# Kernel tuning notes

Hardware: AMD Instinct MI355X
Metric: run time of the kernel (lower is better)

The kernel has to match this reference:

```python
import jax, jax.numpy as jnp
from jax import lax

D_MODEL = 1024
BATCH = 8
SEQ = 2048
DEPTH = 1
DEC_BATCH = 128
DEC_SEQ = 1

N_MEM = 256
RWKV_HEAD = 64
RWKV_HEADS = D_MODEL // RWKV_HEAD
RWKV_WIDTH = RWKV_HEADS * RWKV_HEAD
DECAY_LORA = 64
AAA_LORA = 64
GATE_LORA = 128
RWKV_PROJ = 3 * RWKV_WIDTH + DECAY_LORA + AAA_LORA + GATE_LORA
GN_EPS = 64e-5
LRU_WIDTH = D_MODEL
LRU_BLOCKS = 16
LRU_BLOCK = LRU_WIDTH // LRU_BLOCKS
CONV_WIDTH = 4
LRU_C = 8.0
N_BRANCH = 2
PROJ_WIDTH = RWKV_PROJ + 2 * LRU_WIDTH + N_BRANCH * D_MODEL
XA_HEADS = 4
XA_HEAD = D_MODEL // XA_HEADS
D_FF = 2816
DN_ALPHA = (2.0 * DEPTH) ** 0.25
DN_BETA = (8.0 * DEPTH) ** -0.25
LN_EPS = 1e-5


F32 = jnp.float32


def _layer_norm(x, g, b):
    xf = x.astype(F32)
    mu = jnp.mean(xf, axis=-1, keepdims=True)
    var = jnp.mean(jnp.square(xf - mu), axis=-1, keepdims=True)
    return ((xf - mu) * lax.rsqrt(var + LN_EPS) * g.astype(F32) + b.astype(F32)).astype(x.dtype)


def _swiglu(h, wi, wo):
    u = h @ wi
    gate, up = u[..., :D_FF], u[..., D_FF:]
    return (jax.nn.silu(gate) * up) @ wo


def _rwkv_scan(S0, r, w, k, v, kk, a):
    def step(S, inp):
        r_t, w_t, k_t, v_t, kk_t, a_t = inp
        sa = jnp.einsum('bhvk,bhk->bhv', S, -kk_t)
        S = S * w_t[:, :, None, :] + sa[..., None] * (kk_t * a_t)[:, :, None, :] + v_t[..., None] * k_t[:, :, None, :]
        y = jnp.einsum('bhvk,bhk->bhv', S, r_t)
        return S, y
    xs = tuple(jnp.moveaxis(t, 1, 0) for t in (r, w, k, v, kk, a))
    S, ys = lax.scan(step, S0, xs)
    return S, jnp.moveaxis(ys, 0, 1)


def _lin_combine(c1, c2):
    a1, b1 = c1
    a2, b2 = c2
    return a1 * a2, a2 * b1 + b2


def _mixer(h, S0, shift0, h0, buf0, P):
    B, T, _ = h.shape
    H, N = RWKV_HEADS, RWKV_HEAD
    proj = h @ P['w_in']
    p_rwkv = proj[..., :RWKV_PROJ]
    p_lru = proj[..., RWKV_PROJ:RWKV_PROJ + LRU_WIDTH]
    p_gelu = proj[..., RWKV_PROJ + LRU_WIDTH:RWKV_PROJ + 2 * LRU_WIDTH]
    p_gate = proj[..., RWKV_PROJ + 2 * LRU_WIDTH:]

    prev = jnp.concatenate([shift0[:, None].astype(p_rwkv.dtype), p_rwkv[:, :-1]], axis=1)
    xs = p_rwkv + (prev - p_rwkv) * P['shift_mu']
    W = RWKV_WIDTH
    r = xs[..., :W]
    k = xs[..., W:2 * W]
    v = xs[..., 2 * W:3 * W]
    xw = xs[..., 3 * W:3 * W + DECAY_LORA]
    xa = xs[..., 3 * W + DECAY_LORA:3 * W + DECAY_LORA + AAA_LORA]
    xg = xs[..., 3 * W + DECAY_LORA + AAA_LORA:]
    wlog = -jax.nn.softplus(-(P['decay_w0'] + jnp.tanh(xw) @ P['decay_w2']).astype(F32)) - 0.5
    decay = jnp.exp(-jnp.exp(wlog))
    a = jax.nn.sigmoid((P['aaa_a0'] + xa @ P['aaa_a2']).astype(F32))
    g = jax.nn.sigmoid(xg) @ P['gate_g2']
    rf, kf, vf = r.astype(F32), k.astype(F32), v.astype(F32)
    kk = (kf * P['k_k'].astype(F32)).reshape(B, T, H, N)
    kk = kk / jnp.maximum(jnp.sqrt(jnp.sum(kk * kk, axis=-1, keepdims=True)), 1e-12)
    kf = kf * (1.0 + (a - 1.0) * P['k_a'].astype(F32))
    hd = lambda t: t.reshape(B, T, H, N)
    rh, kh, vh = hd(rf), hd(kf), hd(vf)
    S_new, y = _rwkv_scan(S0.astype(F32), rh, hd(decay), kh, vh, kk, hd(a))
    ym = jnp.mean(y, axis=-1, keepdims=True)
    yv = jnp.mean(jnp.square(y - ym), axis=-1, keepdims=True)
    yn = ((y - ym) * lax.rsqrt(yv + GN_EPS)).reshape(B, T, W) * P['gn_g'].astype(F32) + P['gn_b'].astype(F32)
    bonus = (jnp.sum(rh * kh * P['r_k'].astype(F32), axis=-1, keepdims=True) * vh).reshape(B, T, W)
    rwkv_out = ((yn + bonus) * g.astype(F32)).astype(h.dtype)

    conv_in = jnp.concatenate([buf0.astype(p_lru.dtype), p_lru], axis=1)
    xc = P['conv_b'] + sum(P['conv_w'][j] * conv_in[:, j:j + T] for j in range(CONV_WIDTH))
    new_buf = conv_in[:, -(CONV_WIDTH - 1):]
    xcb = xc.reshape(B, T, LRU_BLOCKS, LRU_BLOCK)
    gr = jax.nn.sigmoid((jnp.einsum('btnc,ncd->btnd', xcb, P['lru_wr']).reshape(B, T, LRU_WIDTH) + P['lru_br']).astype(F32))
    gi = jax.nn.sigmoid((jnp.einsum('btnc,ncd->btnd', xcb, P['lru_wi']).reshape(B, T, LRU_WIDTH) + P['lru_bi']).astype(F32))
    log_a = -LRU_C * gr * jax.nn.softplus(-P['lru_lambda'].astype(F32))
    a_t = jnp.exp(log_a)
    b_t = jnp.sqrt(-jnp.expm1(2.0 * log_a)) * gi * xc.astype(F32)
    b_t = b_t.at[:, 0].add(a_t[:, 0] * h0.astype(F32))
    _, hs = lax.associative_scan(_lin_combine, (a_t, b_t), axis=1)
    lru_out = (hs * jax.nn.gelu(p_gelu.astype(F32))).astype(h.dtype)

    gates = jax.nn.sigmoid(p_gate).reshape(B, T, N_BRANCH, D_MODEL)
    merged = gates[:, :, 0] * rwkv_out + gates[:, :, 1] * lru_out
    out = merged @ P['w_mix_out']
    return out, S_new.astype(h.dtype), p_rwkv[:, -1], hs[:, -1].astype(h.dtype), new_buf


def _xattn(h, mk, mv, wq, wo):
    B, T, _ = h.shape
    q = (h @ wq).reshape(B, T, XA_HEADS, XA_HEAD)
    s = jnp.einsum('bthd,bmhd->bhtm', q, mk).astype(F32) * (XA_HEAD ** -0.5)
    p = jax.nn.softmax(s, axis=-1).astype(h.dtype)
    o = jnp.einsum('bhtm,bmhd->bthd', p, mv).reshape(B, T, D_MODEL)
    return o @ wo


def _layer(h, mk, mv, S0, shift0, h0, buf0, P):
    h = _layer_norm(DN_ALPHA * h + 0.5 * _swiglu(h, P['ffn1_wi'], P['ffn1_wo']), P['ln_g'][0], P['ln_b'][0])
    mix, S_new, shift_new, h_new, buf_new = _mixer(h, S0, shift0, h0, buf0, P)
    h = _layer_norm(DN_ALPHA * h + mix, P['ln_g'][1], P['ln_b'][1])
    h = _layer_norm(DN_ALPHA * h + _xattn(h, mk, mv, P['xa_wq'], P['xa_wo']), P['ln_g'][2], P['ln_b'][2])
    h = _layer_norm(DN_ALPHA * h + 0.5 * _swiglu(h, P['ffn2_wi'], P['ffn2_wo']), P['ln_g'][3], P['ln_b'][3])
    return h, S_new, shift_new, h_new, buf_new


def setup_inputs(seed: int = 0) -> dict:
    key = jax.random.key(seed)
    ks = iter(jax.random.split(key, 64))
    nrm = lambda shape, scale: jax.random.normal(next(ks), shape, F32) * scale
    uni = lambda shape, lo, hi: jax.random.uniform(next(ks), shape, F32, minval=lo, maxval=hi)
    L, D, W = DEPTH, D_MODEL, RWKV_WIDTH
    inv = lambda n: float(n) ** -0.5
    lam_s = uni((L, LRU_WIDTH), 0.9, 0.999) ** (1.0 / LRU_C)
    return {
        'x_prompt': nrm((BATCH, SEQ, D), 1.0),
        'x_sample': nrm((DEC_BATCH, DEC_SEQ, D), 1.0),
        'mem_prompt': nrm((BATCH, N_MEM, D), 1.0),
        'cache_mem_k': nrm((L, DEC_BATCH, N_MEM, XA_HEADS, XA_HEAD), 1.0),
        'cache_mem_v': nrm((L, DEC_BATCH, N_MEM, XA_HEADS, XA_HEAD), 1.0),
        'state_rwkv': nrm((L, DEC_BATCH, RWKV_HEADS, RWKV_HEAD, RWKV_HEAD), 0.5),
        'state_rwkv_shift': nrm((L, DEC_BATCH, RWKV_PROJ), 1.0),
        'state_lru': nrm((L, DEC_BATCH, LRU_WIDTH), 0.5),
        'state_conv': nrm((L, DEC_BATCH, CONV_WIDTH - 1, LRU_WIDTH), 1.0),
        'ln_g': 1.0 + nrm((L, 4, D), 0.02),
        'ln_b': nrm((L, 4, D), 0.02),
        'ffn1_wi': nrm((L, D, 2 * D_FF), inv(D)),
        'ffn1_wo': nrm((L, D_FF, D), inv(D_FF) * DN_BETA),
        'ffn2_wi': nrm((L, D, 2 * D_FF), inv(D)),
        'ffn2_wo': nrm((L, D_FF, D), inv(D_FF) * DN_BETA),
        'w_in': nrm((L, D, PROJ_WIDTH), inv(D)),
        'shift_mu': uni((L, RWKV_PROJ), 0.0, 1.0),
        'decay_w0': uni((L, W), -6.0, -1.0),
        'decay_w2': nrm((L, DECAY_LORA, W), 0.1 * inv(DECAY_LORA)),
        'aaa_a0': nrm((L, W), 0.1),
        'aaa_a2': nrm((L, AAA_LORA, W), 0.1 * inv(AAA_LORA)),
        'gate_g2': nrm((L, GATE_LORA, W), inv(GATE_LORA)),
        'k_k': 0.85 + nrm((L, W), 0.02),
        'k_a': 1.0 + nrm((L, W), 0.02),
        'r_k': nrm((L, RWKV_HEADS, RWKV_HEAD), 0.1),
        'gn_g': 1.0 + nrm((L, W), 0.02),
        'gn_b': nrm((L, W), 0.02),
        'conv_w': nrm((L, CONV_WIDTH, LRU_WIDTH), inv(CONV_WIDTH)),
        'conv_b': nrm((L, LRU_WIDTH), 0.02),
        'lru_wr': nrm((L, LRU_BLOCKS, LRU_BLOCK, LRU_BLOCK), inv(LRU_BLOCK)),
        'lru_br': nrm((L, LRU_WIDTH), 0.02),
        'lru_wi': nrm((L, LRU_BLOCKS, LRU_BLOCK, LRU_BLOCK), inv(LRU_BLOCK)),
        'lru_bi': nrm((L, LRU_WIDTH), 0.02),
        'lru_lambda': jnp.log(lam_s) - jnp.log1p(-lam_s),
        'w_mix_out': nrm((L, D, D), inv(D) * DN_BETA),
        'xa_wq': nrm((L, D, D), inv(D)),
        'xa_wk': nrm((L, D, D), inv(D)),
        'xa_wv': nrm((L, D, D), inv(D)),
        'xa_wo': nrm((L, D, D), inv(D) * DN_BETA),
    }


def reference(x_prompt, x_sample, mem_prompt, cache_mem_k, cache_mem_v, state_rwkv, state_rwkv_shift,
              state_lru, state_conv, ln_g, ln_b, ffn1_wi, ffn1_wo, ffn2_wi, ffn2_wo, w_in, shift_mu,
              decay_w0, decay_w2, aaa_a0, aaa_a2, gate_g2, k_k, k_a, r_k, gn_g, gn_b, conv_w, conv_b,
              lru_wr, lru_br, lru_wi, lru_bi, lru_lambda, w_mix_out, xa_wq, xa_wk, xa_wv, xa_wo):
    dt = x_prompt.dtype
    hp, hs = x_prompt, x_sample
    p_mk, p_mv, p_S, p_sh, p_h, p_cv = [], [], [], [], [], []
    s_S, s_sh, s_h, s_cv = [], [], [], []
    for l in range(DEPTH):
        P = dict(ln_g=ln_g[l], ln_b=ln_b[l], ffn1_wi=ffn1_wi[l], ffn1_wo=ffn1_wo[l], ffn2_wi=ffn2_wi[l],
                 ffn2_wo=ffn2_wo[l], w_in=w_in[l], shift_mu=shift_mu[l], decay_w0=decay_w0[l],
                 decay_w2=decay_w2[l], aaa_a0=aaa_a0[l], aaa_a2=aaa_a2[l], gate_g2=gate_g2[l], k_k=k_k[l],
                 k_a=k_a[l], r_k=r_k[l], gn_g=gn_g[l], gn_b=gn_b[l], conv_w=conv_w[l], conv_b=conv_b[l],
                 lru_wr=lru_wr[l], lru_br=lru_br[l], lru_wi=lru_wi[l], lru_bi=lru_bi[l],
                 lru_lambda=lru_lambda[l], w_mix_out=w_mix_out[l], xa_wq=xa_wq[l], xa_wo=xa_wo[l])
        mk = (mem_prompt @ xa_wk[l]).reshape(BATCH, N_MEM, XA_HEADS, XA_HEAD)
        mv = (mem_prompt @ xa_wv[l]).reshape(BATCH, N_MEM, XA_HEADS, XA_HEAD)
        hp, S1, sh1, h1, b1 = _layer(
            hp, mk, mv,
            jnp.zeros((BATCH, RWKV_HEADS, RWKV_HEAD, RWKV_HEAD), F32),
            jnp.zeros((BATCH, RWKV_PROJ), dt),
            jnp.zeros((BATCH, LRU_WIDTH), F32),
            jnp.zeros((BATCH, CONV_WIDTH - 1, LRU_WIDTH), dt), P)
        p_mk.append(mk); p_mv.append(mv); p_S.append(S1); p_sh.append(sh1); p_h.append(h1); p_cv.append(b1)
# ... rest of the reference not shown
```

## Files before the change

### kernel.hip

```cpp
#include <hip/hip_runtime.h>
#include <hip/hip_cooperative_groups.h>
#include <cstdio>
#include <cstdint>
namespace cg = cooperative_groups;

#define LAS __attribute__((address_space(3)))
typedef unsigned short bf16_t;
typedef short bf16x8 __attribute__((ext_vector_type(8)));
typedef float f32x4 __attribute__((ext_vector_type(4)));
typedef float f32x2 __attribute__((ext_vector_type(2)));
typedef unsigned u32x4 __attribute__((ext_vector_type(4)));
typedef unsigned u32x2 __attribute__((ext_vector_type(2)));

constexpr int D = 1024, T = 2048, NB = 8, MP = NB * T, NS = 128, MT = MP + NS, FF = 2816, RP = 3328, PW = 7424;
constexpr int NWAVES = 8, NTHR = 512;
constexpr float DN_ALPHA = 1.189207115002721f;
constexpr float LN_EPS = 1e-5f, GN_EPS = 64e-5f;

constexpr size_t MiB = 1u << 20;
constexpr size_t WS_WI = 1 * MiB, WS_WO = 12 * MiB, WS_WIN = 19 * MiB, WS_WMIX = 34 * MiB, WS_WQ = 36 * MiB, WS_WOX = 38 * MiB, WS_WKV = 40 * MiB,
                 WS_LORAT = 44 * MiB, WS_LRUT = 46 * MiB, WS_MEMB = 47 * MiB, WS_KB = 51 * MiB, WS_VT = 55 * MiB, WS_HB = 60 * MiB, WS_PRE = 93 * MiB,
                 WS_PR = 158 * MiB, WS_PL = 263 * MiB, WS_GG = 296 * MiB, WS_SG0 = 329 * MiB, WS_GI = 362 * MiB, WS_WD = 395 * MiB, WS_AA = 428 * MiB,
                 WS_G = 461 * MiB, WS_L = 494 * MiB, WS_END = 503 * MiB;
static_assert(WS_G - WS_AA == WS_AA - WS_WD, "WD/AA/G spacing");
static_assert((size_t)MT * RP * 2 <= 105 * MiB && (size_t)MT * D * 2 <= 33 * MiB && (size_t)MT * D * 4 <= 65 * MiB && (size_t)MT * 256 * 2 <= 9 * MiB, "ws map");
constexpr size_t O_YP = 0, O_YS = 16777216, O_PMK = 16908288, O_PMV = 19005440, O_PRWKV = 21102592, O_PSHIFT = 21626880, O_PLRU = 21653504,
                 O_PCONV = 21661696, O_SRWKV = 21686272, O_SSHIFT = 30074880, O_SLRU = 30500864, O_SCONV = 30631936, O_TOTAL = 31025152;

constexpr int LDS_BYTES = 139264;

typedef __bf16 bf16x2_t __attribute__((ext_vector_type(2)));
__device__ __forceinline__ unsigned cvt_pk_bf16(float lo, float hi) { const f32x2 v = {lo, hi}; return __builtin_bit_cast(unsigned, __builtin_convertvector(v, bf16x2_t)); }
__device__ __forceinline__ bf16_t f2bf(float f) { return (bf16_t)(cvt_pk_bf16(f, 0.f) & 0xffffu); }
__device__ __forceinline__ float bf2f(bf16_t h) { return __uint_as_float(((unsigned)h) << 16); }
__device__ __forceinline__ f32x4 unpack4(u32x2 u) { return (f32x4){__uint_as_float(u.x << 16), __uint_as_float(u.x & 0xffff0000u), __uint_as_float(u.y << 16), __uint_as_float(u.y & 0xffff0000u)}; }
__device__ __forceinline__ u32x2 pack4(f32x4 v) { u32x2 r; r.x = cvt_pk_bf16(v.x, v.y); r.y = cvt_pk_bf16(v.z, v.w); return r; }
// ... 196 lines not shown
            bf16_t* base; int ldc, colt; bool sg = false;
            if (pn < 13) { base = PR; ldc = RP; colt = pn * 256; } else { ldc = D; sg = pn >= 17; colt = ((pn - 13) & 3) * 256; base = sg ? SG0 : PL; }
#pragma unroll
            for (int ai = 0; ai < 2; ++ai)
#pragma unroll
                for (int m = 0; m < 4; ++m) { bf16_t* rowp = base + (size_t)EPI_ROWS(ai, m) * ldc + colt + cw;
#pragma unroll
                    for (int bj = 0; bj < 2; ++bj) { f32x4 v0 = acc[ai][bj][m][0], v1 = acc[ai][bj][m][1];
                        if (sg) { v0 = (f32x4){sigm(v0[0]), sigm(v0[1]), sigm(v0[2]), sigm(v0[3])}; v1 = (f32x4){sigm(v1[0]), sigm(v1[1]), sigm(v1[2]), sigm(v1[3])}; }
                        u32x4 w; w.x = cvt_pk_bf16(v0[0], v0[1]); w.y = cvt_pk_bf16(v0[2], v0[3]); w.z = cvt_pk_bf16(v1[0], v1[1]); w.w = cvt_pk_bf16(v1[2], v1[3]);
                        *(u32x4*)(rowp + bj * HALF) = w; } }
        }
    }
};
struct EpiResid {
    static constexpr bool PERM = false, AFTER_DRAIN = false;
    const float* base; float* out; float s;
    __device__ __forceinline__ void operator()(AccRef acc, const Unit& u, int wr, int wc, int fr, int fq) const {
        const int col0 = u.pn * BM + wc * 32 + 4 * fq;
#pragma unroll
        for (int ai = 0; ai < 2; ++ai)
#pragma unroll
            for (int m = 0; m < 4; ++m) { const size_t off = (size_t)EPI_ROWS(ai, m) * D + col0;
#pragma unroll
                for (int bj = 0; bj < 2; ++bj)
#pragma unroll
                    for (int n = 0; n < 2; ++n) { const f32x4 b = *(const f32x4*)(base + off + bj * HALF + n * 16);
                        *(f32x4*)(out + off + bj * HALF + n * 16) = b * DN_ALPHA + acc[ai][bj][m][n] * s; } }
    }
};
struct EpiKV {
    static constexpr bool PERM = false, AFTER_DRAIN = false;
    float *ok, *ov; bf16_t* KB;
    __device__ __forceinline__ void operator()(AccRef acc, const Unit& u, int wr, int wc, int fr, int fq) const {
        const bool isk = u.pn < 4; float* o = isk ? ok : ov; const int col0 = (u.pn & 3) * BM + wc * 32 + 4 * fq;
#pragma unroll
        for (int ai = 0; ai < 2; ++ai)
#pragma unroll
            for (int m = 0; m < 4; ++m) { const size_t off = (size_t)EPI_ROWS(ai, m) * D + col0;
#pragma unroll
                for (int bj = 0; bj < 2; ++bj)
#pragma unroll
                    for (int n = 0; n < 2; ++n) { const f32x4 v = acc[ai][bj][m][n]; *(f32x4*)(o + off + bj * HALF + n * 16) = v;
// ... 128 lines not shown
__device__ __forceinline__ void transpose_item(const float* W, int K, int N, bf16_t* WT, int mapmode, LAS float* scr, int item, int lane) {
    const int nblk = N / 32, kb = item / nblk, nb = item % nblk, k0 = 64 * kb, n0 = 32 * nb;
#pragma unroll 8
    for (int i = 0; i < 32; ++i) { const int kk = 2 * i + (lane >> 5); scr[kk * 33 + (lane & 31)] = W[(size_t)(k0 + kk) * N + n0 + (lane & 31)]; }
    asm volatile("s_waitcnt lgkmcnt(0)" ::: "memory");
    const int c = lane & 7, d0 = map_row(mapmode, n0);
#pragma unroll
    for (int j = 0; j < 4; ++j) { const int n = (lane >> 3) + 8 * j; const LAS float* s = scr + (8 * c) * 33 + n;
        u32x4 o; o.x = cvt_pk_bf16(s[0 * 33], s[1 * 33]); o.y = cvt_pk_bf16(s[2 * 33], s[3 * 33]); o.z = cvt_pk_bf16(s[4 * 33], s[5 * 33]); o.w = cvt_pk_bf16(s[6 * 33], s[7 * 33]);
        *(u32x4*)(WT + (size_t)(d0 + n) * K + k0 + 8 * c) = o; }
    asm volatile("s_waitcnt lgkmcnt(0)" ::: "memory");
}

struct Args { const float* in[39]; float* out; unsigned char* ws; int ph_lo, ph_hi; };

__device__ __forceinline__ void ln_pass(const float* PRE, const float* g, const float* b, float* H, bf16_t* HB, int gw, int ngw, int lane) {
    f32x4 gv[4], bv[4];
#pragma unroll
    for (int j = 0; j < 4; ++j) { gv[j] = *(const f32x4*)(g + 256 * j + 4 * lane); bv[j] = *(const f32x4*)(b + 256 * j + 4 * lane); }
    for (int row = gw; row < MT; row += ngw) {
        const float* p = PRE + (size_t)row * D + 4 * lane;
        f32x4 v[4]; float s = 0.f;
#pragma unroll
        for (int j = 0; j < 4; ++j) { v[j] = *(const f32x4*)(p + 256 * j); s += (v[j].x + v[j].y) + (v[j].z + v[j].w); }
        const float mean = wave_sum(s) * (1.f / D); float s2 = 0.f;
#pragma unroll
        for (int j = 0; j < 4; ++j) { v[j] = v[j] - mean; s2 += (v[j].x * v[j].x + v[j].y * v[j].y) + (v[j].z * v[j].z + v[j].w * v[j].w); }
        const float rstd = 1.0f / sqrtf(wave_sum(s2) * (1.f / D) + LN_EPS);
#pragma unroll
        for (int j = 0; j < 4; ++j) { const f32x4 o = v[j] * rstd * gv[j] + bv[j];
            *(f32x4*)(H + (size_t)row * D + 256 * j + 4 * lane) = o;
            if (HB) *(u32x2*)(HB + (size_t)row * D + 256 * j + 4 * lane) = pack4(o); }
    }
}

#define XB_TMO      128
#define XB_XCNT(j)  (256  + 64 * (j))
#define XB_XSUB(j)  (1280 + 64 * (j))
#define XB_XGEN(j)  (2304 + 64 * (j))
#define XB_TOP      3328
#define XB_TOPGEN   3392
#define XCD_BAR_WORDS 3456
#define XB_SPIN_CAP (1u << 22)
__device__ __forceinline__ unsigned xb_ld(unsigned* p)              { return __hip_atomic_load(p, __ATOMIC_RELAXED, __HIP_MEMORY_SCOPE_AGENT); }
__device__ __forceinline__ unsigned xb_add(unsigned* p, unsigned v) { return __hip_atomic_fetch_add(p, v, __ATOMIC_RELAXED, __HIP_MEMORY_SCOPE_AGENT); }
__device__ __forceinline__ unsigned xb_xcc_id() { return (unsigned)__builtin_amdgcn_s_getreg((3 << 11) | 20) & 0xFu; }
#define XB_SPIN(cond, bar) do { unsigned _sp = 0; while (cond) { __builtin_amdgcn_s_sleep(1); \
// ... 35 lines not shown
            XB_SPIN(xb_ld(&bar[XB_XGEN(x)]) == gen, bar);
            __builtin_amdgcn_fence(__ATOMIC_ACQUIRE, "agent");
            asm volatile("s_waitcnt vmcnt(0)" ::: "memory");
        }
    }
    __syncthreads();
}

#define PH_IDS const int tid = opaque(threadIdx.x), lane = tid & 63, wave = __builtin_amdgcn_readfirstlane(tid >> 6), gw = bx * NWAVES + wave, gt = bx * NTHR + tid; (void)lane; (void)gw; (void)gt; PH_PTRS
#define PH_PTRS \
    unsigned char* ws = args.ws; float* out = args.out; \
    bf16_t *WI = (bf16_t*)(ws + WS_WI), *WO = (bf16_t*)(ws + WS_WO), *WIN = (bf16_t*)(ws + WS_WIN), *WMIX = (bf16_t*)(ws + WS_WMIX), *WQ = (bf16_t*)(ws + WS_WQ), *WOX = (bf16_t*)(ws + WS_WOX), \
           *WKV = (bf16_t*)(ws + WS_WKV), *LORAT = (bf16_t*)(ws + WS_LORAT), *LRUT = (bf16_t*)(ws + WS_LRUT), *MEMB = (bf16_t*)(ws + WS_MEMB), *KB = (bf16_t*)(ws + WS_KB), *VT = (bf16_t*)(ws + WS_VT), \
           *HB = (bf16_t*)(ws + WS_HB), *PR = (bf16_t*)(ws + WS_PR), *PL = (bf16_t*)(ws + WS_PL), *GG = (bf16_t*)(ws + WS_GG), *SG0 = (bf16_t*)(ws + WS_SG0), *GI = (bf16_t*)(ws + WS_GI), \
           *WD = (bf16_t*)(ws + WS_WD), *AA = (bf16_t*)(ws + WS_AA), *GB = (bf16_t*)(ws + WS_G), *LB = (bf16_t*)(ws + WS_L); \
    bf16_t *ACT = PR, *XC = HB, *MB = HB, *GR = PL, *LO = GI, *QB = PL, *PB = GG, *OB = SG0; \
    float *PRE = (float*)(ws + WS_PRE), *Y = PRE, *H = out; \
    (void)WI; (void)WO; (void)WIN; (void)WMIX; (void)WQ; (void)WOX; (void)WKV; (void)LORAT; (void)LRUT; (void)MEMB; (void)KB; (void)VT; (void)HB; (void)PR; (void)PL; (void)GG; (void)SG0; (void)GI; \
    (void)WD; (void)AA; (void)GB; (void)LB; (void)ACT; (void)XC; (void)MB; (void)GR; (void)LO; (void)QB; (void)PB; (void)OB; (void)PRE; (void)Y; (void)H;
#define INP(k) (args.in[k])
#ifndef PHSEL
#define PHSEL(k) true
#endif
template <int ph>
__device__ __forceinline__ void run_phase(const Args& args, LAS unsigned char* lds, const int G, const int bx, const bool fin = true) {
    const int ngw = G * NWAVES, ngt = G * NTHR; (void)ngw; (void)ngt;
    switch (ph) {
    case 0: if (PHSEL(0)) { PH_IDS
        const float *x_prompt = INP(0), *x_sample = INP(1), *mem_prompt = INP(2), *decay_w2 = INP(18), *aaa_a2 = INP(20), *gate_g2 = INP(21), *lru_wr = INP(29), *lru_wi = INP(31);
        LAS float* scr = (LAS float*)(lds + wave * 16384);
        constexpr int I_WI = 16 * (2 * FF / 32), I_WO = (FF / 64) * 32, I_WIN = 16 * (PW / 32), I_SQ = 16 * 32;
        constexpr int NIT = I_WI + I_WO + I_WIN + 5 * I_SQ;
// ... 4 lines not shown
            if (r < I_WIN) { transpose_item(INP(15), D, PW, WIN, 2, scr, r, lane); continue; } r -= I_WIN;
            if (r < I_SQ) { transpose_item(INP(34), D, D, WMIX, 0, scr, r, lane); continue; } r -= I_SQ;
            if (r < I_SQ) { transpose_item(INP(35), D, D, WQ, 0, scr, r, lane); continue; } r -= I_SQ;
            if (r < I_SQ) { transpose_item(INP(36), D, D, WKV, 0, scr, r, lane); continue; } r -= I_SQ;
            if (r < I_SQ) { transpose_item(INP(37), D, D, WKV + (size_t)D * D, 0, scr, r, lane); continue; } r -= I_SQ;
            transpose_item(INP(38), D, D, WOX, 0, scr, r, lane);
        }
        for (int i = gt; i < 3072 * 256; i += ngt) { const int n = i >> 8, k = i & 255; float v = 0.f;
            if (n < 1024) { if (k < 64) v = decay_w2[k * 1024 + n]; } else if (n < 2048) { if (k >= 64 && k < 128) v = aaa_a2[(k - 64) * 1024 + (n - 1024)]; } else { if (k >= 128) v = gate_g2[(k - 128) * 1024 + (n - 2048)]; }
            LORAT[i] = f2bf(v); }
        for (int i = gt; i < 2048 * 256; i += ngt) { const int n = i >> 8, k = i & 255; const int q = n >> 8, bj = (n >> 7) & 1, j = n & 127;
            const int c = 128 * q + j, nb = c >> 6, d = c & 63; const int cin = 256 * (q >> 1) + k; float v = 0.f;
            if ((cin >> 6) == nb) v = (bj ? lru_wi : lru_wr)[(nb * 64 + (cin & 63)) * 64 + d];
            LRUT[i] = f2bf(v); }
        for (int i = gt; i < MT * D / 4; i += ngt) { const f32x4 v = (i < MP * D / 4) ? ((const f32x4*)x_prompt)[i] : ((const f32x4*)x_sample)[i - MP * D / 4];
            ((f32x4*)H)[i] = v; ((u32x2*)HB)[i] = pack4(v); }
        for (int i = gt; i < NB * 256 * D / 4; i += ngt) ((u32x2*)MEMB)[i] = pack4(((const f32x4*)mem_prompt)[i]);
    } break;

    case 1: case 16: if (PHSEL(1)) { PH_IDS
        { pg8::Gemm g{HB, WI, D, D, D}; pg8::Sched S; S.init(MP / 256, 2 * FF / 256, G, bx, 0, D, D); pg8::EpiSwiglu E{ACT}; pg8::gemm_phase(lds, g, S, E); }
        skinny<true>(HB, D, WI, D, D, 0, 2 * FF / 256, 0, bx, G, tid, [&](int row, int tile, int cin, f32x4 a, f32x4 b) {
            f32x4 o = (f32x4){silu(a[0]) * b[0], silu(a[1]) * b[1], silu(a[2]) * b[2], silu(a[3]) * b[3]};
            *(u32x2*)(ACT + (size_t)row * FF + tile * 128 + cin) = pack4(o); });
        if (ph == 1) {
        { pg8::Gemm g{MEMB, WKV, D, D, D}; pg8::Sched S; S.init(8, 8, G, bx, 0, D, D); pg8::EpiKV E{out + O_PMK, out + O_PMV, KB}; pg8::gemm_phase(lds, g, S, E); }
        { pg8::Gemm g{WKV + (size_t)D * D, MEMB, D, D, D}; pg8::Sched S; S.init(4, 8, G, bx, 0, D, D); pg8::EpiBf16 E{VT, NB * 256, 1.0f}; pg8::gemm_phase(lds, g, S, E); }
        }
    } break;
    case 2: case 17: if (PHSEL(2)) { PH_IDS
        { pg8::Gemm g{ACT, WO, FF, FF, FF}; pg8::Sched S; S.init(MP / 256, D / 256, G, bx, 0, FF, FF); pg8::EpiResid E{H, PRE, 0.5f}; pg8::gemm_phase(lds, g, S, E); }
        skinny<false>(ACT, FF, WO, FF, FF, 0, D / 256, 0, bx, G, tid, [&](int row, int tile, int cin, f32x4 a, f32x4) {
            const size_t off = (size_t)row * D + tile * 256 + cin; *(f32x4*)(PRE + off) = *(const f32x4*)(H + off) * DN_ALPHA + a * 0.5f; });
    } break;
    case 3: case 10: case 15: case 18: if (PHSEL(3)) { PH_IDS
        const float *ln_g = INP(9), *ln_b = INP(10);
        const int li = ph == 3 ? 0 : (ph == 10 ? 1 : (ph == 15 ? 2 : 3));
        ln_pass(PRE, ln_g + li * D, ln_b + li * D, H, ph == 18 ? (bf16_t*)nullptr : HB, gw, ngw, lane);
    } break;
    case 4: if (PHSEL(4)) { PH_IDS
        { pg8::Gemm g{HB, WIN, D, D, D}; pg8::Sched S; S.init(MP / 256, PW / 256, G, bx, 0, D, D); pg8::EpiProj E{PR, PL, GG, SG0}; pg8::gemm_phase(lds, g, S, E); }
        skinny<false>(HB, D, WIN, D, D, 0, 17, 0, bx, G, tid, [&](int row, int tile, int cin, f32x4 a, f32x4) {
            if (tile < 13) *(u32x2*)(PR + (size_t)row * RP + tile * 256 + cin) = pack4(a); else *(u32x2*)(PL + (size_t)row * D + (tile - 13) * 256 + cin) = pack4(a); });
        skinny<false>(HB, D, WIN, D, D, 25, 29, 0, bx, G, tid, [&](int row, int tile, int cin, f32x4 a, f32x4) {
            *(u32x2*)(SG0 + (size_t)row * D + (tile - 25) * 256 + cin) = pack4((f32x4){sigm(a[0]), sigm(a[1]), sigm(a[2]), sigm(a[3])}); });
        skinny<true>(HB, D, WIN, D, D, 17, 25, 0, bx, G, tid, [&](int row, int tile, int cin, f32x4 a, f32x4 b) {
            *(u32x2*)(GG + (size_t)row * D + (tile - 17) * 128 + cin) = pack4((f32x4){gelu_t(a[0]) * sigm(b[0]), gelu_t(a[1]) * sigm(b[1]), gelu_t(a[2]) * sigm(b[2]), gelu_t(a[3]) * sigm(b[3])}); });
    } break;
    case 5: if (PHSEL(5)) { PH_IDS
        const float *state_shift = INP(6), *state_conv = INP(8), *shift_mu = INP(16), *conv_w = INP(27), *conv_b = INP(28);
        for (int row = gw; row < MT; row += ngw) {
            const bool smp = row >= MP; const int t = row & (T - 1), b = row >> 11, si = row - MP;
            { const int c = 3072 + 4 * lane; const f32x4 p = unpack4(*(const u32x2*)(PR + (size_t)row * RP + c));
// ... 60 lines not shown
                    const f32x4 pr = unpack4(q_r[it]), pk = unpack4(q_k[it]), pv = unpack4(q_v[it]);
                    const f32x4 r = pr + (unpack4(q_rp[it]) - pr) * mu_r, k = pk + (unpack4(q_kp[it]) - pk) * mu_k, v = pv + (unpack4(q_vp[it]) - pv) * mu_v;
                    const f32x4 e = unpack4(q_e[it]), a = unpack4(q_a[it]);
                    const f32x4 w = (f32x4){__expf(-e[0]), __expf(-e[1]), __expf(-e[2]), __expf(-e[3])};
                    f32x4 kk = k * kkc; const float n2 = red16(dot4(kk, kk)); kk = kk * (1.0f / fmaxf(sqrtf(n2), 1e-12f));
                    const f32x4 kp = k * (1.0f + (a - 1.0f) * kac), bv = kk * a, wrv = w * r;
                    const float br = red16(dot4(bv, r)), kr = red16(dot4(kp, r));
                    const int o = tt * 64 + 4 * cgq;
                    *(LAS f32x4*)(V + 0 * TC * 64 + o) = -kk; *(LAS f32x4*)(V + 1 * TC * 64 + o) = wrv; *(LAS f32x4*)(V + 2 * TC * 64 + o) = w;
                    *(LAS f32x4*)(V + 3 * TC * 64 + o) = bv; *(LAS f32x4*)(V + 4 * TC * 64 + o) = kp; *(LAS f32x4*)(V + 5 * TC * 64 + o) = v;
                    if (cgq == 0) *(LAS f32x2*)(SCb + buf * TC * 2 + 2 * tt) = (f32x2){br, kr};
                }
            };
            auto storeY = [&](int chunk, int buf) {
                const int t2 = ptid >> 3, r4 = (ptid & 7) * 4;
                *(f32x4*)(Y + ((size_t)b * T + chunk * TC + t2) * D + h * 64 + 32 * half + r4) = *(const LAS f32x4*)(YBb + buf * TC * 32 + t2 * 32 + r4);
            };
            const int r8 = lane >> 3, kq = lane & 7, rowl = 8 * (wave & 3) + r8, srow = 32 * half + rowl;
            f32x2 S0 = (f32x2){0.f, 0.f}, S1 = S0, S2 = S0, S3 = S0;
            if (producer) {
                mu_r = *(const f32x4*)(shift_mu + chb); mu_k = *(const f32x4*)(shift_mu + 1024 + chb); mu_v = *(const f32x4*)(shift_mu + 2048 + chb);
                kkc = *(const f32x4*)(k_k + chb); kac = *(const f32x4*)(k_a + chb);
                issue(0); derive(0); issue(1);
            }
            __syncthreads();
            for (int chunk = 0; chunk < T / TC; ++chunk) {
                const int buf = chunk & 1;
                if (producer) {
                    if (chunk > 0) storeY(chunk - 1, buf ^ 1);
                    if (chunk + 1 < T / TC) { derive(buf ^ 1); if (chunk + 2 < T / TC) issue(chunk + 2); }
                } else {
                    const LAS float* V = VECb + buf * VB + 8 * kq; const LAS float* SCp = SCb + buf * TC * 2;
                    LAS float* YBp = (kq == 0) ? (YBb + buf * TC * 32 + rowl) : (YBb + 2 * TC * 32 + wave * 64 + lane); const int ystr = (kq == 0) ? 32 : 0;
                    const LAS float* Vv = VECb + buf * VB + 5 * TC * 64 + srow;
#define SCAN_LOAD(X, t_) const LAS float* p##X = V + (t_) * 64; \
                        f32x4 nkA##X = *(const LAS f32x4*)(p##X), nkB##X = *(const LAS f32x4*)(p##X + 4), wrA##X = *(const LAS f32x4*)(p##X + 1 * TC * 64), wrB##X = *(const LAS f32x4*)(p##X + 1 * TC * 64 + 4), \
                              wA##X = *(const LAS f32x4*)(p##X + 2 * TC * 64), wB##X = *(const LAS f32x4*)(p##X + 2 * TC * 64 + 4), bA##X = *(const LAS f32x4*)(p##X + 3 * TC * 64), bB##X = *(const LAS f32x4*)(p##X + 3 * TC * 64 + 4), \
                              kA##X = *(const LAS f32x4*)(p##X + 4 * TC * 64), kB##X = *(const LAS f32x4*)(p##X + 4 * TC * 64 + 4); float vv##X = Vv[(t_) * 64]; f32x2 sc##X = *(const LAS f32x2*)(SCp + 2 * (t_));
#define SCAN_STEP(X, t_) { const f32x2 sc = sc##X; \
                        f32x2 da = S0 * (f32x2){nkA##X[0], nkA##X[1]}; da = S1 * (f32x2){nkA##X[2], nkA##X[3]} + da; da = S2 * (f32x2){nkB##X[0], nkB##X[1]} + da; da = S3 * (f32x2){nkB##X[2], nkB##X[3]} + da; \
                        f32x2 dz = S0 * (f32x2){wrA##X[0], wrA##X[1]}; dz = S1 * (f32x2){wrA##X[2], wrA##X[3]} + dz; dz = S2 * (f32x2){wrB##X[0], wrB##X[1]} + dz; dz = S3 * (f32x2){wrB##X[2], wrB##X[3]} + dz; \
                        float sa = da.x + da.y, z = dz.x + dz.y; \
                        sa += dppf<0xB1>(sa); z += dppf<0xB1>(z); sa += dppf<0x4E>(sa); z += dppf<0x4E>(z); sa += dppf<0x141>(sa); z += dppf<0x141>(z); \
                        const float y = z + sa * sc.x + vv##X * sc.y; const f32x2 sa2 = (f32x2){sa, sa}, vv2 = (f32x2){vv##X, vv##X}; \
                        S0 = S0 * (f32x2){wA##X[0], wA##X[1]} + (f32x2){bA##X[0], bA##X[1]} * sa2 + (f32x2){kA##X[0], kA##X[1]} * vv2; \
                        S1 = S1 * (f32x2){wA##X[2], wA##X[3]} + (f32x2){bA##X[2], bA##X[3]} * sa2 + (f32x2){kA##X[2], kA##X[3]} * vv2; \
                        S2 = S2 * (f32x2){wB##X[0], wB##X[1]} + (f32x2){bB##X[0], bB##X[1]} * sa2 + (f32x2){kB##X[0], kB##X[1]} * vv2; \
                        S3 = S3 * (f32x2){wB##X[2], wB##X[3]} + (f32x2){bB##X[2], bB##X[3]} * sa2 + (f32x2){kB##X[2], kB##X[3]} * vv2; \
                        YBp[(t_) * ystr] = y; }
                    { SCAN_LOAD(a, 0)
#pragma unroll 1
                      for (int t = 0; t < TC; t += 2) {
                          SCAN_LOAD(b, t + 1)
                          __builtin_amdgcn_sched_barrier(0);
                          SCAN_STEP(a, t)
                          __builtin_amdgcn_sched_barrier(0);
                          { const LAS float* pn = V + (t + 2) * 64;
                            nkAa = *(const LAS f32x4*)(pn); nkBa = *(const LAS f32x4*)(pn + 4); wrAa = *(const LAS f32x4*)(pn + 1 * TC * 64); wrBa = *(const LAS f32x4*)(pn + 1 * TC * 64 + 4);
                            wAa = *(const LAS f32x4*)(pn + 2 * TC * 64); wBa = *(const LAS f32x4*)(pn + 2 * TC * 64 + 4); bAa = *(const LAS f32x4*)(pn + 3 * TC * 64); bBa = *(const LAS f32x4*)(pn + 3 * TC * 64 + 4);
                            kAa = *(const LAS f32x4*)(pn + 4 * TC * 64); kBa = *(const LAS f32x4*)(pn + 4 * TC * 64 + 4); vva = Vv[(t + 2) * 64]; sca = *(const LAS f32x2*)(SCp + 2 * (t + 2)); }
                          __builtin_amdgcn_sched_barrier(0);
                          SCAN_STEP(b, t + 1)
                          __builtin_amdgcn_sched_barrier(0);
// ... 23 lines not shown
                const f32x4 kp = k * (1.0f + (a - 1.0f) * *(const f32x4*)(k_a + chb)), bv = kk * a, wrv = w * r;
                const float br = red16(dot4(bv, r)), kr = red16(dot4(kp, r));
                if (lane < 16) *(LAS f32x4*)(V1 + 320 + 4 * cgq) = v;
                asm volatile("s_waitcnt lgkmcnt(0)" ::: "memory");
                const f32x4 nk = -kk;
                const size_t sbase = ((size_t)i * 16 + h) * 4096;
#pragma unroll 4
                for (int rg = 0; rg < 16; ++rg) {
                    const int srow = 4 * rg + (lane >> 4);
                    f32x4 S = *(const f32x4*)(state_rwkv + sbase + srow * 64 + 4 * cgq);
                    const float vv = V1[320 + srow];
                    const float sa = red16(dot4(S, nk)), z = red16(dot4(S, wrv));
                    const float y = z + sa * br + vv * kr;
                    S = S * w + bv * sa + kp * vv;
                    *(f32x4*)(out + O_SRWKV + sbase + srow * 64 + 4 * cgq) = S;
                    if (cgq == 0) Y[row * D + h * 64 + srow] = y;
                }
                asm volatile("s_waitcnt lgkmcnt(0)" ::: "memory");
            }
        }
        __syncthreads();
        if (fin) {
            LAS f32x2* sA = (LAS f32x2*)lds; LAS f32x2* sB = (LAS f32x2*)(lds + 4096);
            for (int unit = bx; unit < 128; unit += G) {
                const int b = unit >> 4, l32 = tid & 31, ch = (unit & 15) * 64 + 2 * l32, seg = tid >> 5, t0 = seg * 128;
                const f32x2 lam = *(const f32x2*)(lru_lambda + ch); const float sp0 = softplus_(-lam.x), sp1 = softplus_(-lam.y);
                const size_t base = ((size_t)b * T + t0) * D + ch;
                float A0 = 1.f, B0 = 0.f, A1 = 1.f, B1 = 0.f;
#pragma unroll 8
                for (int t = 0; t < 128; ++t) { const size_t o = base + (size_t)t * D;
                    const unsigned gr = *(const unsigned*)(GR + o), gi = *(const unsigned*)(GI + o), xc = *(const unsigned*)(XC + o);
// ... 28 lines not shown
    case 8: if (PHSEL(8)) { PH_IDS
        const float *state_shift = INP(6), *shift_mu = INP(16), *k_a = INP(23), *r_k = INP(24), *gn_g = INP(25), *gn_b = INP(26);
        for (int row = gw; row < MT; row += ngw) {
            const bool smp = row >= MP; const int t = row & (T - 1), si = row - MP;
#pragma unroll
            for (int j = 0; j < 4; ++j) { const int c = 256 * j + 4 * lane;
                const bf16_t* base = PR + (size_t)row * RP + c;
                const f32x4 pr = unpack4(*(const u32x2*)(base)), pk = unpack4(*(const u32x2*)(base + 1024)), pv = unpack4(*(const u32x2*)(base + 2048));
                f32x4 qr = (f32x4){0.f, 0.f, 0.f, 0.f}, qk = qr, qv = qr;
                if (smp) { const float* sb = state_shift + (size_t)si * RP + c; qr = *(const f32x4*)(sb); qk = *(const f32x4*)(sb + 1024); qv = *(const f32x4*)(sb + 2048); }
                else if (t > 0) { qr = unpack4(*(const u32x2*)(base - RP)); qk = unpack4(*(const u32x2*)(base - RP + 1024)); qv = unpack4(*(const u32x2*)(base - RP + 2048)); }
                const f32x4 r = pr + (qr - pr) * *(const f32x4*)(shift_mu + c), k = pk + (qk - pk) * *(const f32x4*)(shift_mu + 1024 + c), v = pv + (qv - pv) * *(const f32x4*)(shift_mu + 2048 + c);
                const f32x4 a = unpack4(*(const u32x2*)(AA + (size_t)row * D + c));
                const f32x4 kp = k * (1.0f + (a - 1.0f) * *(const f32x4*)(k_a + c));
                const float bon = red16(dot4(r * kp, *(const f32x4*)(r_k + c)));
                const f32x4 y = *(const f32x4*)(Y + (size_t)row * D + c);
                const float mean = red16((y.x + y.y) + (y.z + y.w)) * (1.0f / 64.0f);
                const f32x4 dy = y - mean; const float var = red16(dot4(dy, dy)) * (1.0f / 64.0f);
                const f32x4 yn = dy * (1.0f / sqrtf(var + GN_EPS)) * *(const f32x4*)(gn_g + c) + *(const f32x4*)(gn_b + c);
                const f32x4 gg = unpack4(*(const u32x2*)(GB + (size_t)row * D + c)), s0 = unpack4(*(const u32x2*)(SG0 + (size_t)row * D + c)), lo_ = unpack4(*(const u32x2*)(LO + (size_t)row * D + c));
                const f32x4 mg = s0 * ((yn + v * bon) * gg) + lo_;
                *(u32x2*)(MB + (size_t)row * D + c) = pack4(mg); }
        }
        __syncthreads();
        { LAS float* scr = (LAS float*)(lds + wave * 16384);
          constexpr int I_WI = 16 * (2 * FF / 32), I_WO = (FF / 64) * 32;
          for (int it = gw; it < I_WI + I_WO; it += ngw) { if (it < I_WI) transpose_item(INP(13), D, 2 * FF, WI, 1, scr, it, lane); else transpose_item(INP(14), FF, D, WO, 0, scr, it - I_WI, lane); } }
    } break;
    case 9: case 14: if (PHSEL(9)) { PH_IDS
        const bf16_t* Am = ph == 9 ? MB : OB; const bf16_t* Wt = ph == 9 ? WMIX : WOX;
        { pg8::Gemm g{Am, Wt, D, D, D}; pg8::Sched S; S.init(MP / 256, D / 256, G, bx, 0, D, D); pg8::EpiResid E{H, PRE, 1.0f}; pg8::gemm_phase(lds, g, S, E); }
        skinny<false>(Am, D, Wt, D, D, 0, D / 256, 0, bx, G, tid, [&](int row, int tile, int cin, f32x4 a, f32x4) {
            const size_t off = (size_t)row * D + tile * 256 + cin; *(f32x4*)(PRE + off) = *(const f32x4*)(H + off) * DN_ALPHA + a; });
    } break;
    case 11: if (PHSEL(11)) { PH_IDS
        const float qs = 0.0625f * 1.4426950408889634f;
        { pg8::Gemm g{HB, WQ, D, D, D}; pg8::Sched S; S.init(MP / 256, D / 256, G, bx, 0, D, D); pg8::EpiBf16 E{QB, D, qs}; pg8::gemm_phase(lds, g, S, E); }
        skinny<false>(HB, D, WQ, D, D, 0, D / 256, 0, bx, G, tid, [&](int row, int tile, int cin, f32x4 a, f32x4) { *(u32x2*)(QB + (size_t)row * D + tile * 256 + cin) = pack4(a * qs); });
    } break;
    case 12: if (PHSEL(12)) { PH_IDS
        const float *cache_k = INP(3), *cache_v = INP(4);
        { pg8::Gemm g{QB, KB, D, D, 256}; pg8::Sched S; S.init(MP / 256, 4, G, bx, 2, D, D); pg8::EpiSoftmax E{PB}; pg8::gemm_phase(lds, g, S, E); }
        __syncthreads();
        LAS float* sS = (LAS float*)lds;
        LAS float* sO = (LAS float*)(lds + 4096);
        for (int un = bx; un < NS * 4; un += G) {
            const int i = un >> 2, h = un & 3;
            const f32x4 q = unpack4(*(const u32x2*)(QB + (size_t)(MP + i) * D + h * 256 + 4 * lane));
// ... 81 lines not shown
```

Baseline: 2.284 ms.

## Store residual stream and pre-norm buffers in bf16, prefetch rows in LayerNorm

The fp32 residual copy H and the pre-LayerNorm buffer PRE/Y become bf16, and the residual epilogues read the bf16 HB activations instead of fp32 H. The fp32 output is written only in the final LN. This cuts HBM traffic on several full-sequence passes. LN now software-prefetches the next row, the K/V GEMM block schedules are rotated, and the RWKV scan step is reassociated to shorten dependency chains. The risk is precision loss, because the residual is now held in bf16 across layers.

```diff
diff --git a/kernel.hip b/kernel.hip
--- a/kernel.hip
+++ b/kernel.hip
@@ -19,7 +19,7 @@
 
 constexpr size_t MiB = 1u << 20;
 constexpr size_t WS_WI = 1 * MiB, WS_WO = 12 * MiB, WS_WIN = 19 * MiB, WS_WMIX = 34 * MiB, WS_WQ = 36 * MiB, WS_WOX = 38 * MiB, WS_WKV = 40 * MiB,
-                 WS_LORAT = 44 * MiB, WS_LRUT = 46 * MiB, WS_MEMB = 47 * MiB, WS_KB = 51 * MiB, WS_VT = 55 * MiB, WS_HB = 60 * MiB, WS_PRE = 93 * MiB,
+                 WS_LORAT = 44 * MiB, WS_LRUT = 46 * MiB, WS_MEMB = 47 * MiB, WS_KB = 51 * MiB, WS_VT = 55 * MiB, WS_HB = 60 * MiB, WS_PRE = 93 * MiB, WS_XC = 125 * MiB + MiB / 2,
                  WS_PR = 158 * MiB, WS_PL = 263 * MiB, WS_GG = 296 * MiB, WS_SG0 = 329 * MiB, WS_GI = 362 * MiB, WS_WD = 395 * MiB, WS_AA = 428 * MiB,
                  WS_G = 461 * MiB, WS_L = 494 * MiB, WS_END = 503 * MiB;
 static_assert(WS_G - WS_AA == WS_AA - WS_WD, "WD/AA/G spacing");
@@ -246,19 +246,20 @@
     }
 };
 struct EpiResid {
-    static constexpr bool PERM = false, AFTER_DRAIN = false;
-    const float* base; float* out; float s;
+    static constexpr bool PERM = true, AFTER_DRAIN = false;
+    const bf16_t* base; bf16_t* out; float s;
     __device__ __forceinline__ void operator()(AccRef acc, const Unit& u, int wr, int wc, int fr, int fq) const {
-        const int col0 = u.pn * BM + wc * 32 + 4 * fq;
+        const int col0 = u.pn * BM + wc * 32 + 8 * fq;
 #pragma unroll
         for (int ai = 0; ai < 2; ++ai)
 #pragma unroll
             for (int m = 0; m < 4; ++m) { const size_t off = (size_t)EPI_ROWS(ai, m) * D + col0;
 #pragma unroll
-                for (int bj = 0; bj < 2; ++bj)
-#pragma unroll
-                    for (int n = 0; n < 2; ++n) { const f32x4 b = *(const f32x4*)(base + off + bj * HALF + n * 16);
-                        *(f32x4*)(out + off + bj * HALF + n * 16) = b * DN_ALPHA + acc[ai][bj][m][n] * s; } }
+                for (int bj = 0; bj < 2; ++bj) { const u32x4 bb = *(const u32x4*)(base + off + bj * HALF);
+                    const f32x4 b0 = unpack4((u32x2){bb.x, bb.y}), b1 = unpack4((u32x2){bb.z, bb.w});
+                    const f32x4 v0 = b0 * DN_ALPHA + acc[ai][bj][m][0] * s, v1 = b1 * DN_ALPHA + acc[ai][bj][m][1] * s;
+                    u32x4 w; w.x = cvt_pk_bf16(v0[0], v0[1]); w.y = cvt_pk_bf16(v0[2], v0[3]); w.z = cvt_pk_bf16(v1[0], v1[1]); w.w = cvt_pk_bf16(v1[2], v1[3]);
+                    *(u32x4*)(out + off + bj * HALF) = w; } }
     }
 };
 struct EpiKV {
@@ -417,23 +418,36 @@
 
 struct Args { const float* in[39]; float* out; unsigned char* ws; int ph_lo, ph_hi; };
 
-__device__ __forceinline__ void ln_pass(const float* PRE, const float* g, const float* b, float* H, bf16_t* HB, int gw, int ngw, int lane) {
+__device__ __forceinline__ void ln_pass(const bf16_t* PRE, const float* g, const float* b, float* Hf, bf16_t* HB, int gw, int ngw, int lane) {
     f32x4 gv[4], bv[4];
 #pragma unroll
     for (int j = 0; j < 4; ++j) { gv[j] = *(const f32x4*)(g + 256 * j + 4 * lane); bv[j] = *(const f32x4*)(b + 256 * j + 4 * lane); }
-    for (int row = gw; row < MT; row += ngw) {
-        const float* p = PRE + (size_t)row * D + 4 * lane;
+    int row = gw;
+    u32x2 q[4], qn[4];
+    if (row < MT) {
+#pragma unroll
+        for (int j = 0; j < 4; ++j) q[j] = *(const u32x2*)(PRE + (size_t)row * D + 4 * lane + 256 * j);
+    }
+    while (row < MT) {
+        const int nrow = row + ngw;
+        if (nrow < MT) {
+#pragma unroll
+            for (int j = 0; j < 4; ++j) qn[j] = *(const u32x2*)(PRE + (size_t)nrow * D + 4 * lane + 256 * j);
+        }
         f32x4 v[4]; float s = 0.f;
 #pragma unroll
-        for (int j = 0; j < 4; ++j) { v[j] = *(const f32x4*)(p + 256 * j); s += (v[j].x + v[j].y) + (v[j].z + v[j].w); }
+        for (int j = 0; j < 4; ++j) { v[j] = unpack4(q[j]); s += (v[j].x + v[j].y) + (v[j].z + v[j].w); }
         const float mean = wave_sum(s) * (1.f / D); float s2 = 0.f;
 #pragma unroll
         for (int j = 0; j < 4; ++j) { v[j] = v[j] - mean; s2 += (v[j].x * v[j].x + v[j].y * v[j].y) + (v[j].z * v[j].z + v[j].w * v[j].w); }
         const float rstd = 1.0f / sqrtf(wave_sum(s2) * (1.f / D) + LN_EPS);
 #pragma unroll
         for (int j = 0; j < 4; ++j) { const f32x4 o = v[j] * rstd * gv[j] + bv[j];
-            *(f32x4*)(H + (size_t)row * D + 256 * j + 4 * lane) = o;
+            if (Hf) *(f32x4*)(Hf + (size_t)row * D + 256 * j + 4 * lane) = o;
             if (HB) *(u32x2*)(HB + (size_t)row * D + 256 * j + 4 * lane) = pack4(o); }
+#pragma unroll
+        for (int j = 0; j < 4; ++j) q[j] = qn[j];
+        row = nrow;
     }
 }
 
@@ -499,8 +513,8 @@
            *WKV = (bf16_t*)(ws + WS_WKV), *LORAT = (bf16_t*)(ws + WS_LORAT), *LRUT = (bf16_t*)(ws + WS_LRUT), *MEMB = (bf16_t*)(ws + WS_MEMB), *KB = (bf16_t*)(ws + WS_KB), *VT = (bf16_t*)(ws + WS_VT), \
            *HB = (bf16_t*)(ws + WS_HB), *PR = (bf16_t*)(ws + WS_PR), *PL = (bf16_t*)(ws + WS_PL), *GG = (bf16_t*)(ws + WS_GG), *SG0 = (bf16_t*)(ws + WS_SG0), *GI = (bf16_t*)(ws + WS_GI), \
            *WD = (bf16_t*)(ws + WS_WD), *AA = (bf16_t*)(ws + WS_AA), *GB = (bf16_t*)(ws + WS_G), *LB = (bf16_t*)(ws + WS_L); \
-    bf16_t *ACT = PR, *XC = HB, *MB = HB, *GR = PL, *LO = GI, *QB = PL, *PB = GG, *OB = SG0; \
-    float *PRE = (float*)(ws + WS_PRE), *Y = PRE, *H = out; \
+    bf16_t *ACT = PR, *XC = (bf16_t*)(ws + WS_XC), *MB = XC, *GR = PL, *LO = GI, *QB = PL, *PB = GG, *OB = SG0; \
+    bf16_t *PRE = (bf16_t*)(ws + WS_PRE), *Y = PRE; float* H = out; \
     (void)WI; (void)WO; (void)WIN; (void)WMIX; (void)WQ; (void)WOX; (void)WKV; (void)LORAT; (void)LRUT; (void)MEMB; (void)KB; (void)VT; (void)HB; (void)PR; (void)PL; (void)GG; (void)SG0; (void)GI; \
     (void)WD; (void)AA; (void)GB; (void)LB; (void)ACT; (void)XC; (void)MB; (void)GR; (void)LO; (void)QB; (void)PB; (void)OB; (void)PRE; (void)Y; (void)H;
 #define INP(k) (args.in[k])
@@ -535,7 +549,7 @@
             if ((cin >> 6) == nb) v = (bj ? lru_wi : lru_wr)[(nb * 64 + (cin & 63)) * 64 + d];
             LRUT[i] = f2bf(v); }
         for (int i = gt; i < MT * D / 4; i += ngt) { const f32x4 v = (i < MP * D / 4) ? ((const f32x4*)x_prompt)[i] : ((const f32x4*)x_sample)[i - MP * D / 4];
-            ((f32x4*)H)[i] = v; ((u32x2*)HB)[i] = pack4(v); }
+            ((u32x2*)HB)[i] = pack4(v); }
         for (int i = gt; i < NB * 256 * D / 4; i += ngt) ((u32x2*)MEMB)[i] = pack4(((const f32x4*)mem_prompt)[i]);
     } break;
 
@@ -545,19 +559,19 @@
             f32x4 o = (f32x4){silu(a[0]) * b[0], silu(a[1]) * b[1], silu(a[2]) * b[2], silu(a[3]) * b[3]};
             *(u32x2*)(ACT + (size_t)row * FF + tile * 128 + cin) = pack4(o); });
         if (ph == 1) {
-        { pg8::Gemm g{MEMB, WKV, D, D, D}; pg8::Sched S; S.init(8, 8, G, bx, 0, D, D); pg8::EpiKV E{out + O_PMK, out + O_PMV, KB}; pg8::gemm_phase(lds, g, S, E); }
-        { pg8::Gemm g{WKV + (size_t)D * D, MEMB, D, D, D}; pg8::Sched S; S.init(4, 8, G, bx, 0, D, D); pg8::EpiBf16 E{VT, NB * 256, 1.0f}; pg8::gemm_phase(lds, g, S, E); }
+        { pg8::Gemm g{MEMB, WKV, D, D, D}; pg8::Sched S; S.init(8, 8, G, G - 1 - bx, 0, D, D); pg8::EpiKV E{out + O_PMK, out + O_PMV, KB}; pg8::gemm_phase(lds, g, S, E); }
+        { pg8::Gemm g{WKV + (size_t)D * D, MEMB, D, D, D}; pg8::Sched S; S.init(4, 8, G, (2 * G - 65 - bx) % G, 0, D, D); pg8::EpiBf16 E{VT, NB * 256, 1.0f}; pg8::gemm_phase(lds, g, S, E); }
         }
     } break;
     case 2: case 17: if (PHSEL(2)) { PH_IDS
-        { pg8::Gemm g{ACT, WO, FF, FF, FF}; pg8::Sched S; S.init(MP / 256, D / 256, G, bx, 0, FF, FF); pg8::EpiResid E{H, PRE, 0.5f}; pg8::gemm_phase(lds, g, S, E); }
+        { pg8::Gemm g{ACT, WO, FF, FF, FF}; pg8::Sched S; S.init(MP / 256, D / 256, G, bx, 0, FF, FF); pg8::EpiResid E{HB, PRE, 0.5f}; pg8::gemm_phase(lds, g, S, E); }
         skinny<false>(ACT, FF, WO, FF, FF, 0, D / 256, 0, bx, G, tid, [&](int row, int tile, int cin, f32x4 a, f32x4) {
-            const size_t off = (size_t)row * D + tile * 256 + cin; *(f32x4*)(PRE + off) = *(const f32x4*)(H + off) * DN_ALPHA + a * 0.5f; });
+            const size_t off = (size_t)row * D + tile * 256 + cin; *(u32x2*)(PRE + off) = pack4(unpack4(*(const u32x2*)(HB + off)) * DN_ALPHA + a * 0.5f); });
     } break;
     case 3: case 10: case 15: case 18: if (PHSEL(3)) { PH_IDS
         const float *ln_g = INP(9), *ln_b = INP(10);
         const int li = ph == 3 ? 0 : (ph == 10 ? 1 : (ph == 15 ? 2 : 3));
-        ln_pass(PRE, ln_g + li * D, ln_b + li * D, H, ph == 18 ? (bf16_t*)nullptr : HB, gw, ngw, lane);
+        ln_pass(PRE, ln_g + li * D, ln_b + li * D, ph == 18 ? H : (float*)nullptr, ph == 18 ? (bf16_t*)nullptr : HB, gw, ngw, lane);
     } break;
     case 4: if (PHSEL(4)) { PH_IDS
         { pg8::Gemm g{HB, WIN, D, D, D}; pg8::Sched S; S.init(MP / 256, PW / 256, G, bx, 0, D, D); pg8::EpiProj E{PR, PL, GG, SG0}; pg8::gemm_phase(lds, g, S, E); }
@@ -648,7 +662,7 @@
             };
             auto storeY = [&](int chunk, int buf) {
                 const int t2 = ptid >> 3, r4 = (ptid & 7) * 4;
-                *(f32x4*)(Y + ((size_t)b * T + chunk * TC + t2) * D + h * 64 + 32 * half + r4) = *(const LAS f32x4*)(YBb + buf * TC * 32 + t2 * 32 + r4);
+                *(u32x2*)(Y + ((size_t)b * T + chunk * TC + t2) * D + h * 64 + 32 * half + r4) = pack4(*(const LAS f32x4*)(YBb + buf * TC * 32 + t2 * 32 + r4));
             };
             const int r8 = lane >> 3, kq = lane & 7, rowl = 8 * (wave & 3) + r8, srow = 32 * half + rowl;
             f32x2 S0 = (f32x2){0.f, 0.f}, S1 = S0, S2 = S0, S3 = S0;
@@ -672,15 +686,19 @@
                               wA##X = *(const LAS f32x4*)(p##X + 2 * TC * 64), wB##X = *(const LAS f32x4*)(p##X + 2 * TC * 64 + 4), bA##X = *(const LAS f32x4*)(p##X + 3 * TC * 64), bB##X = *(const LAS f32x4*)(p##X + 3 * TC * 64 + 4), \
                               kA##X = *(const LAS f32x4*)(p##X + 4 * TC * 64), kB##X = *(const LAS f32x4*)(p##X + 4 * TC * 64 + 4); float vv##X = Vv[(t_) * 64]; f32x2 sc##X = *(const LAS f32x2*)(SCp + 2 * (t_));
 #define SCAN_STEP(X, t_) { const f32x2 sc = sc##X; \
-                        f32x2 da = S0 * (f32x2){nkA##X[0], nkA##X[1]}; da = S1 * (f32x2){nkA##X[2], nkA##X[3]} + da; da = S2 * (f32x2){nkB##X[0], nkB##X[1]} + da; da = S3 * (f32x2){nkB##X[2], nkB##X[3]} + da; \
-                        f32x2 dz = S0 * (f32x2){wrA##X[0], wrA##X[1]}; dz = S1 * (f32x2){wrA##X[2], wrA##X[3]} + dz; dz = S2 * (f32x2){wrB##X[0], wrB##X[1]} + dz; dz = S3 * (f32x2){wrB##X[2], wrB##X[3]} + dz; \
+                        f32x2 da = S0 * (f32x2){nkA##X[0], nkA##X[1]}, db = S1 * (f32x2){nkA##X[2], nkA##X[3]}; da = S2 * (f32x2){nkB##X[0], nkB##X[1]} + da; db = S3 * (f32x2){nkB##X[2], nkB##X[3]} + db; \
+                        f32x2 dz = S0 * (f32x2){wrA##X[0], wrA##X[1]}, dy = S1 * (f32x2){wrA##X[2], wrA##X[3]}; dz = S2 * (f32x2){wrB##X[0], wrB##X[1]} + dz; dy = S3 * (f32x2){wrB##X[2], wrB##X[3]} + dy; \
+                        da = da + db; dz = dz + dy; \
                         float sa = da.x + da.y, z = dz.x + dz.y; \
+                          \
+                        const f32x2 vv2 = (f32x2){vv##X, vv##X}; \
+                        const f32x2 T0 = S0 * (f32x2){wA##X[0], wA##X[1]} + (f32x2){kA##X[0], kA##X[1]} * vv2, T1 = S1 * (f32x2){wA##X[2], wA##X[3]} + (f32x2){kA##X[2], kA##X[3]} * vv2, \
+                                    T2 = S2 * (f32x2){wB##X[0], wB##X[1]} + (f32x2){kB##X[0], kB##X[1]} * vv2, T3 = S3 * (f32x2){wB##X[2], wB##X[3]} + (f32x2){kB##X[2], kB##X[3]} * vv2; \
+                        const float yb = vv##X * sc.y; \
                         sa += dppf<0xB1>(sa); z += dppf<0xB1>(z); sa += dppf<0x4E>(sa); z += dppf<0x4E>(z); sa += dppf<0x141>(sa); z += dppf<0x141>(z); \
-                        const float y = z + sa * sc.x + vv##X * sc.y; const f32x2 sa2 = (f32x2){sa, sa}, vv2 = (f32x2){vv##X, vv##X}; \
-                        S0 = S0 * (f32x2){wA##X[0], wA##X[1]} + (f32x2){bA##X[0], bA##X[1]} * sa2 + (f32x2){kA##X[0], kA##X[1]} * vv2; \
-                        S1 = S1 * (f32x2){wA##X[2], wA##X[3]} + (f32x2){bA##X[2], bA##X[3]} * sa2 + (f32x2){kA##X[2], kA##X[3]} * vv2; \
-                        S2 = S2 * (f32x2){wB##X[0], wB##X[1]} + (f32x2){bB##X[0], bB##X[1]} * sa2 + (f32x2){kB##X[0], kB##X[1]} * vv2; \
-                        S3 = S3 * (f32x2){wB##X[2], wB##X[3]} + (f32x2){bB##X[2], bB##X[3]} * sa2 + (f32x2){kB##X[2], kB##X[3]} * vv2; \
+                        const f32x2 sa2 = (f32x2){sa, sa}; \
+                        S0 = (f32x2){bA##X[0], bA##X[1]} * sa2 + T0; S1 = (f32x2){bA##X[2], bA##X[3]} * sa2 + T1; S2 = (f32x2){bB##X[0], bB##X[1]} * sa2 + T2; S3 = (f32x2){bB##X[2], bB##X[3]} * sa2 + T3; \
+                        const float y = (z + yb) + sa * sc.x; \
                         YBp[(t_) * ystr] = y; }
                     { SCAN_LOAD(a, 0)
 #pragma unroll 1
@@ -734,7 +752,7 @@
                     const float y = z + sa * br + vv * kr;
                     S = S * w + bv * sa + kp * vv;
                     *(f32x4*)(out + O_SRWKV + sbase + srow * 64 + 4 * cgq) = S;
-                    if (cgq == 0) Y[row * D + h * 64 + srow] = y;
+                    if (cgq == 0) Y[row * D + h * 64 + srow] = f2bf(y);
                 }
                 asm volatile("s_waitcnt lgkmcnt(0)" ::: "memory");
             }
@@ -793,7 +811,7 @@
                 const f32x4 a = unpack4(*(const u32x2*)(AA + (size_t)row * D + c));
                 const f32x4 kp = k * (1.0f + (a - 1.0f) * *(const f32x4*)(k_a + c));
                 const float bon = red16(dot4(r * kp, *(const f32x4*)(r_k + c)));
-                const f32x4 y = *(const f32x4*)(Y + (size_t)row * D + c);
+                const f32x4 y = unpack4(*(const u32x2*)(Y + (size_t)row * D + c));
                 const float mean = red16((y.x + y.y) + (y.z + y.w)) * (1.0f / 64.0f);
                 const f32x4 dy = y - mean; const float var = red16(dot4(dy, dy)) * (1.0f / 64.0f);
                 const f32x4 yn = dy * (1.0f / sqrtf(var + GN_EPS)) * *(const f32x4*)(gn_g + c) + *(const f32x4*)(gn_b + c);
@@ -808,9 +826,9 @@
     } break;
     case 9: case 14: if (PHSEL(9)) { PH_IDS
         const bf16_t* Am = ph == 9 ? MB : OB; const bf16_t* Wt = ph == 9 ? WMIX : WOX;
-        { pg8::Gemm g{Am, Wt, D, D, D}; pg8::Sched S; S.init(MP / 256, D / 256, G, bx, 0, D, D); pg8::EpiResid E{H, PRE, 1.0f}; pg8::gemm_phase(lds, g, S, E); }
+        { pg8::Gemm g{Am, Wt, D, D, D}; pg8::Sched S; S.init(MP / 256, D / 256, G, bx, 0, D, D); pg8::EpiResid E{HB, PRE, 1.0f}; pg8::gemm_phase(lds, g, S, E); }
         skinny<false>(Am, D, Wt, D, D, 0, D / 256, 0, bx, G, tid, [&](int row, int tile, int cin, f32x4 a, f32x4) {
-            const size_t off = (size_t)row * D + tile * 256 + cin; *(f32x4*)(PRE + off) = *(const f32x4*)(H + off) * DN_ALPHA + a; });
+            const size_t off = (size_t)row * D + tile * 256 + cin; *(u32x2*)(PRE + off) = pack4(unpack4(*(const u32x2*)(HB + off)) * DN_ALPHA + a); });
     } break;
     case 11: if (PHSEL(11)) { PH_IDS
         const float qs = 0.0625f * 1.4426950408889634f;
```

Measured after the change: 2.149 ms. 1.06x faster.
